# Performance work log

Measured on AMD Instinct MI355X. Metric: run time of the kernel, lower is better.

## Reference

```python
"""Hybrid streaming-encoder residual block (DEPTH layers), chunk-causal.

Per layer: pre-RMSNorm -> ONE combined input projection whose columns are
partitioned into two parallel head groups (Hymba-style):
  group A: RG-LRU channel groups (width-4 causal depthwise conv + real-gated
           linear recurrence, GeLU output gate)
  group B: chunked band attention (own chunk + 8 previous chunks) with QK-norm
           and a learned clipped relative-position bias per head
Each group output is RMS-normalised with its own gain, the groups are
concatenated and mixed by ONE output projection, then added to the residual.
Then pre-RMSNorm squared-ReLU MLP, then a Gemma-3n style per-layer input
embedding: residual += sigmoid(W_g rmsnorm(residual)) * (W_p p[i]).

Inputs:
  x (BATCH, SEQ, D_MODEL) float32, p (DEPTH, BATCH, SEQ, PLE_DIM) float32,
  all parameters stacked over a leading DEPTH axis.
Output: (BATCH, SEQ, D_MODEL).
"""
import jax, jax.numpy as jnp
from jax import lax

D_MODEL = 1024
BATCH = 8
SEQ = 8192
DEPTH = 1

CHUNK = 64
PLE_DIM = 256
MIX_WIDTH = D_MODEL
LRU_WIDTH = MIX_WIDTH // 2
LRU_BLOCKS = 8
LRU_BLOCK_W = LRU_WIDTH // LRU_BLOCKS
LRU_C = 8.0
CONV_W = 4
ATTN_WIDTH = MIX_WIDTH - LRU_WIDTH
HEAD_DIM = 64
N_HEADS = ATTN_WIDTH // HEAD_DIM
LEFT_CHUNKS = 8
BAND = (LEFT_CHUNKS + 1) * CHUNK
MAX_REL = 256
D_FF = 4 * D_MODEL
EPS = 1e-6
NEG_INF = -1e30
IN_WIDTH = 2 * LRU_WIDTH + 3 * ATTN_WIDTH


def rms_norm(x, g):
    xf = x.astype(jnp.float32)
    y = xf * lax.rsqrt(jnp.mean(xf * xf, axis=-1, keepdims=True) + EPS)
    return (y * g.astype(jnp.float32)).astype(x.dtype)


def causal_depthwise_conv(x, w, b):
    s_len = x.shape[1]
    xp = jnp.pad(x, ((0, 0), (CONV_W - 1, 0), (0, 0)))
    y = xp[:, 0:s_len] * w[0]
    for tap in range(1, CONV_W):
        y = y + xp[:, tap:tap + s_len] * w[tap]
    return y + b


def block_diag_linear(x, w, b):
    bsz, s_len, _ = x.shape
    xb = x.reshape(bsz, s_len, LRU_BLOCKS, LRU_BLOCK_W)
    y = jnp.einsum("bsnc,ncd->bsnd", xb, w)
    return y.reshape(bsz, s_len, LRU_WIDTH) + b


def rg_lru(x, w_r, b_r, w_i, b_i, lam):
    xf = x.astype(jnp.float32)
    r = jax.nn.sigmoid(block_diag_linear(xf, w_r.astype(jnp.float32), b_r.astype(jnp.float32)))
    i = jax.nn.sigmoid(block_diag_linear(xf, w_i.astype(jnp.float32), b_i.astype(jnp.float32)))
    log_a = -LRU_C * r * jax.nn.softplus(-lam.astype(jnp.float32))
    a = jnp.exp(log_a)
    mult = jnp.sqrt(jnp.maximum(-jnp.expm1(2.0 * log_a), 0.0))
    u = mult * (i * xf)

    def combine(left, right):
        a1, b1 = left
        a2, b2 = right
        return a1 * a2, a2 * b1 + b2

    _, h = lax.associative_scan(combine, (a, u), axis=1)
    return h.astype(x.dtype)


def chunk_band_attention(q, k, v, bias, key_valid):
    s_len = q.shape[0]
    n_chunks = s_len // CHUNK
    qc = q.reshape(n_chunks, CHUNK, N_HEADS, HEAD_DIM)
    pad = ((LEFT_CHUNKS, 0), (0, 0), (0, 0), (0, 0))
    kp = jnp.pad(k.reshape(n_chunks, CHUNK, N_HEADS, HEAD_DIM), pad)
    vp = jnp.pad(v.reshape(n_chunks, CHUNK, N_HEADS, HEAD_DIM), pad)
    band_idx = jnp.arange(n_chunks)[:, None] + jnp.arange(LEFT_CHUNKS + 1)[None, :]
    kb = kp[band_idx].reshape(n_chunks, BAND, N_HEADS, HEAD_DIM)
    vb = vp[band_idx].reshape(n_chunks, BAND, N_HEADS, HEAD_DIM)
    scores = jnp.einsum("nqhd,nkhd->nhqk", qc, kb).astype(jnp.float32) * (HEAD_DIM ** -0.5)
    scores = scores + bias[None]
    scores = jnp.where(key_valid[:, None, None, :], scores, NEG_INF)
    probs = jax.nn.softmax(scores, axis=-1).astype(v.dtype)
    out = jnp.einsum("nhqk,nkhd->nqhd", probs, vb)
    return out.reshape(s_len, N_HEADS, HEAD_DIM)


def setup_inputs(seed: int = 0) -> dict:
    key = jax.random.key(seed)
    ks = jax.random.split(key, 24)
    f32 = jnp.float32

    def nrm(k, shape, scale):
        return jax.random.normal(k, shape, f32) * scale

    def gain(k, shape):
        return 1.0 + 0.02 * jax.random.normal(k, shape, f32)

    a0 = jax.random.uniform(ks[9], (DEPTH, LRU_WIDTH), f32, minval=0.9, maxval=0.999)
    s0 = a0 ** (1.0 / LRU_C)
    lru_lambda = jnp.log(s0) - jnp.log1p(-s0)
    return {
        "x": jax.random.normal(ks[0], (BATCH, SEQ, D_MODEL), f32),
        "p": jax.random.normal(ks[1], (DEPTH, BATCH, SEQ, PLE_DIM), f32),
        "norm_mix_g": gain(ks[2], (DEPTH, D_MODEL)),
        "w_in": nrm(ks[3], (DEPTH, D_MODEL, IN_WIDTH), D_MODEL ** -0.5),
        "conv_w": nrm(ks[4], (DEPTH, CONV_W, LRU_WIDTH), CONV_W ** -0.5),
        "conv_b": nrm(ks[5], (DEPTH, LRU_WIDTH), 0.02),
        "w_rg": nrm(ks[6], (DEPTH, LRU_BLOCKS, LRU_BLOCK_W, LRU_BLOCK_W), LRU_BLOCK_W ** -0.5),
        "b_rg": nrm(ks[7], (DEPTH, LRU_WIDTH), 0.02),
        "w_ig": nrm(ks[8], (DEPTH, LRU_BLOCKS, LRU_BLOCK_W, LRU_BLOCK_W), LRU_BLOCK_W ** -0.5),
        "b_ig": nrm(ks[10], (DEPTH, LRU_WIDTH), 0.02),
        "lru_lambda": lru_lambda,
        "q_norm_g": gain(ks[11], (DEPTH, HEAD_DIM)),
        "k_norm_g": gain(ks[12], (DEPTH, HEAD_DIM)),
        "rel_bias": nrm(ks[13], (DEPTH, N_HEADS, 2 * MAX_REL + 1), 0.1),
        "out_norm_lru_g": gain(ks[14], (DEPTH, LRU_WIDTH)),
        "out_norm_attn_g": gain(ks[15], (DEPTH, ATTN_WIDTH)),
        "w_out": nrm(ks[16], (DEPTH, MIX_WIDTH, D_MODEL), MIX_WIDTH ** -0.5),
        "norm_mlp_g": gain(ks[17], (DEPTH, D_MODEL)),
        "w_up": nrm(ks[18], (DEPTH, D_MODEL, D_FF), D_MODEL ** -0.5),
        "w_down": nrm(ks[19], (DEPTH, D_FF, D_MODEL), D_FF ** -0.5),
        "norm_ple_g": gain(ks[20], (DEPTH, D_MODEL)),
        "w_ple_gate": nrm(ks[21], (DEPTH, D_MODEL, D_MODEL), D_MODEL ** -0.5),
        "w_ple_proj": nrm(ks[22], (DEPTH, PLE_DIM, D_MODEL), PLE_DIM ** -0.5),
    }


def reference(x, p, norm_mix_g, w_in, conv_w, conv_b, w_rg, b_rg, w_ig, b_ig,
              lru_lambda, q_norm_g, k_norm_g, rel_bias, out_norm_lru_g,
              out_norm_attn_g, w_out, norm_mlp_g, w_up, w_down, norm_ple_g,
              w_ple_gate, w_ple_proj):
    bsz, s_len, _ = x.shape
    n_chunks = s_len // CHUNK

    q_in_chunk = jnp.arange(CHUNK)[:, None]
    k_in_band = jnp.arange(BAND)[None, :]
    rel = q_in_chunk + LEFT_CHUNKS * CHUNK - k_in_band
    rel_idx = jnp.clip(rel, -MAX_REL, MAX_REL) + MAX_REL
    key_chunk = jnp.arange(n_chunks)[:, None] - LEFT_CHUNKS + (jnp.arange(BAND) // CHUNK)[None, :]
    key_valid = key_chunk >= 0

    splits = [LRU_WIDTH, 2 * LRU_WIDTH, 2 * LRU_WIDTH + ATTN_WIDTH,
              2 * LRU_WIDTH + 2 * ATTN_WIDTH]

    h = x
    for i in range(DEPTH):
        u = rms_norm(h, norm_mix_g[i])
        proj = u @ w_in[i]
        x_lru, g_lru, q, k, v = jnp.split(proj, splits, axis=-1)

        x_lru = causal_depthwise_conv(x_lru, conv_w[i], conv_b[i])
        y_lru = rg_lru(x_lru, w_rg[i], b_rg[i], w_ig[i], b_ig[i], lru_lambda[i])
        y_lru = y_lru * jax.nn.gelu(g_lru)

        q = rms_norm(q.reshape(bsz, s_len, N_HEADS, HEAD_DIM), q_norm_g[i])
        k = rms_norm(k.reshape(bsz, s_len, N_HEADS, HEAD_DIM), k_norm_g[i])
        v = v.reshape(bsz, s_len, N_HEADS, HEAD_DIM)
        bias = rel_bias[i][:, rel_idx].astype(jnp.float32)
        y_attn = lax.map(lambda qkv: chunk_band_attention(qkv[0], qkv[1], qkv[2], bias, key_valid),
                         (q, k, v))
        y_attn = y_attn.reshape(bsz, s_len, ATTN_WIDTH)

        merged = jnp.concatenate([rms_norm(y_lru, out_norm_lru_g[i]),
                                  rms_norm(y_attn, out_norm_attn_g[i])], axis=-1)
        h = h + merged @ w_out[i]

        u = rms_norm(h, norm_mlp_g[i])
        h = h + jnp.square(jax.nn.relu(u @ w_up[i])) @ w_down[i]

        gate = jax.nn.sigmoid(rms_norm(h, norm_ple_g[i]) @ w_ple_gate[i])
        h = h + gate * (p[i] @ w_ple_proj[i])
    return h
```

## Files before the change

### kernel.hip

```cpp
#include <hip/hip_runtime.h>
#include <hip/hip_cooperative_groups.h>
#include <cstdio>
#include <cstdint>
namespace cg = cooperative_groups;
__device__ __forceinline__ int lane_id_v() { int l; asm volatile("v_mbcnt_lo_u32_b32 %0, -1, 0\n\tv_mbcnt_hi_u32_b32 %0, -1, %0" : "=v"(l)); return l; }
namespace pg8 {
#define PG8_LAS __attribute__((address_space(3)))
typedef unsigned short bf16_t;
typedef short bf16x8 __attribute__((ext_vector_type(8)));
typedef float f32x4 __attribute__((ext_vector_type(4)));
typedef unsigned u32x4 __attribute__((ext_vector_type(4)));
constexpr int BM = 256, BK = 64, HALF = 128, HTB = HALF * BK * 2  , STAGE_BYTES = 8 * HTB, NXCD = 8, WGM = 8;

__host__ __device__ __forceinline__ int lds_byte(int r, int c) { const int st = (r >> 4) * 2 + (c >> 5), rr = r & 15, cc = c & 31, ob = rr * 64 + cc * 2; return st * 1024 + (ob ^ (((ob >> 9) & 1) << 5)); }
__host__ __device__ __forceinline__ void stage_rc(int b, int& R, int& C) { const int st = b / 1024, sb = b % 1024, swz = sb ^ (((sb >> 9) & 1) << 5); R = (st >> 1) * 16 + swz / 64; C = (st & 1) * 32 + (swz % 64) / 2; }
__host__ __device__ __forceinline__ int perm32(int rho) { const int n = rho >> 4, i = rho & 15; return 8 * (i >> 2) + 4 * n + (i & 3); }

struct Unit { int pm, pn; };
struct Gemm { const bf16_t* A; const bf16_t* Bt; int M, N, K; };

struct StaticOrder {
    int nM, nN, nwg, G, c, rev;
    __host__ __device__ void init(int M, int N, int G_, int c_, int rev_ = 0) { nM = M / BM; nN = N / BM; nwg = nM * nN; G = G_; c = c_; rev = rev_; }
    __host__ __device__ bool next(int i, Unit& u) const {
        const int cnt = (nwg - c + G - 1) / G; if (i < 0 || i >= cnt) return false;
        const long L = (long)(rev ? cnt - 1 - i : i) * G + c;
        int wgid = (int)L; { const int q = nwg / NXCD, r = nwg % NXCD, xcd = wgid % NXCD, off = wgid / NXCD; wgid = (xcd < r ? xcd * (q + 1) : r * (q + 1) + (xcd - r) * q) + off; }
        const int nig = WGM * nN, gid = wgid / nig, fm = gid * WGM, gsz = (nM - fm) < WGM ? (nM - fm) : WGM;
        u.pm = fm + ((wgid % nig) % gsz); u.pn = (wgid % nig) / gsz; return true;
    }
    __device__ __forceinline__ void a_ready(const Unit&) const {}
    __device__ __forceinline__ void done(const Unit&) const {}
};

__device__ __forceinline__ unsigned cvt_pk_bf16(float lo, float hi) { unsigned r; asm volatile("v_cvt_pk_bf16_f32 %0, %1, %2" : "=v"(r) : "v"(lo), "v"(hi)); return r; }
typedef float f32x2 __attribute__((ext_vector_type(2)));
template <class Epi, class Sched, bool ALIGN_EPI = false, bool SP2 = false, bool EPI2 = false>
__device__ __forceinline__ void gemm_phase(PG8_LAS unsigned char* lds, const Gemm g, const Sched& S, const Epi& E, const int wave_u) {
    int tid_ = wave_u * 64 + lane_id_v(); asm volatile("" : "+v"(tid_));
    const int tid = tid_, wid = __builtin_amdgcn_readfirstlane(tid >> 6), lane = tid & 63, wr = wid >> 2, wc = wid & 3, fr = lane & 15, fq = lane >> 4;
    const int K = g.K, nt = K / BK;
    unsigned voffA[2], voffB[2];
#pragma unroll
    for (int i = 0; i < 2; ++i) { int R, C; stage_rc(tid * 16 + i * 8192, R, C); const int Rp = Epi::PERM ? perm32(R & 31) : (R & 31); const int Rb = Epi::HEADMAP ? (64 * (R >> 5) + Rp) : ((R & ~31) + Rp);
        voffA[i] = (unsigned)(R * K + C) * 2u; voffB[i] = (unsigned)(Rb * K + C) * 2u; }
    const size_t kstep = (size_t)(BK * 2);
    const size_t hstep = (size_t)HALF * K * 2;
    const size_t hstepB = Epi::HEADMAP ? (size_t)32 * K * 2 : hstep;
    const size_t tstep = 2 * hstep;
    const unsigned ldsw = (unsigned)wid * 1024u;
    const int aoff = lds_byte(wr * 64 + fr, fq * 8), boff = lds_byte(wc * 32 + fr, fq * 8);
#define PG8_SA(b, h) (((b) * 2 + (h)) * HTB)
#define PG8_SB(b, h) ((4 + (b) * 2 + (h)) * HTB)
#define PG8_STAGE(bufoff, gbase, voff) do { _Pragma("unroll") for (int _i = 0; _i < 2; ++_i) \
        __builtin_amdgcn_global_load_lds((const unsigned*)((const char*)(gbase) + (voff)[_i]), (PG8_LAS unsigned*)(lds + (bufoff) + ldsw + _i * 8192), 16, 0, 0); } while (0)
#define PG8_LDA(dst, b, h) do { _Pragma("unroll") for (int m = 0; m < 4; ++m) _Pragma("unroll") for (int k = 0; k < 2; ++k) dst[m][k] = *(const PG8_LAS bf16x8*)(lds + PG8_SA(b, h) + aoff + m * 2048 + k * 1024); } while (0)
#define PG8_LDB(dst, b, h) do { _Pragma("unroll") for (int n = 0; n < 2; ++n) _Pragma("unroll") for (int k = 0; k < 2; ++k) dst[n][k] = *(const PG8_LAS bf16x8*)(lds + PG8_SB(b, h) + boff + n * 2048 + k * 1024); } while (0)
#define PG8_MMA(ai, bj, At, Bt) do { __builtin_amdgcn_s_setprio(1); _Pragma("unroll") for (int m = 0; m < 4; ++m) _Pragma("unroll") for (int n = 0; n < 2; ++n) _Pragma("unroll") for (int k = 0; k < 2; ++k) \
        acc[ai][bj][m][n] = __builtin_amdgcn_mfma_f32_16x16x32_bf16(Bt[n][k], At[m][k], acc[ai][bj][m][n], 0, 0, 0); __builtin_amdgcn_s_setprio(0); } while (0)
#define PG8_WAIT_V(n) asm volatile("s_waitcnt vmcnt(" #n ")" ::: "memory")
#define PG8_WAIT_L(n) asm volatile("s_waitcnt lgkmcnt(" #n ")" ::: "memory")
#define PG8_BAR __builtin_amdgcn_s_barrier()
#define PG8_SCHED __builtin_amdgcn_sched_barrier(0)
    Unit cur, nxt; int ui = 0;
    if (!S.next(0, cur)) return;
    f32x4 acc[2][2][4][2];
#pragma unroll
    for (int a = 0; a < 2; ++a)
#pragma unroll
        for (int b = 0; b < 2; ++b)
#pragma unroll
            for (int m = 0; m < 4; ++m)
#pragma unroll
                for (int n = 0; n < 2; ++n) acc[a][b][m][n] = (f32x4){0.f, 0.f, 0.f, 0.f};
    bf16x8 At[4][2], B0[2][2], B1[2][2];
    const char* cA = (const char*)g.A + (size_t)cur.pm * tstep; const char* cB = (const char*)g.Bt + (size_t)cur.pn * tstep;
    S.a_ready(cur);
    if constexpr (SP2) {
        PG8_STAGE(PG8_SB(0, 0), cB, voffB); PG8_STAGE(PG8_SB(0, 1), cB + hstepB, voffB); PG8_STAGE(PG8_SA(0, 0), cA, voffA); PG8_STAGE(PG8_SA(0, 1), cA + hstep, voffA);
        if (wr == 1) PG8_BAR;
        PG8_WAIT_V(2); PG8_BAR;
        PG8_STAGE(PG8_SB(1, 0), cB + kstep, voffB); PG8_STAGE(PG8_SA(1, 0), cA + kstep, voffA); PG8_STAGE(PG8_SB(1, 1), cB + hstepB + kstep, voffB);
        PG8_WAIT_V(6); PG8_BAR;
    } else {
        PG8_STAGE(PG8_SB(0, 0), cB, voffB); PG8_STAGE(PG8_SA(0, 0), cA, voffA); PG8_STAGE(PG8_SB(0, 1), cB + hstepB, voffB); PG8_STAGE(PG8_SA(0, 1), cA + hstep, voffA);
        if (wr == 1) PG8_BAR;
        PG8_WAIT_V(4); PG8_BAR;
        PG8_STAGE(PG8_SB(1, 0), cB + kstep, voffB); PG8_STAGE(PG8_SA(1, 0), cA + kstep, voffA); PG8_STAGE(PG8_SB(1, 1), cB + hstepB + kstep, voffB);
        PG8_WAIT_V(6); PG8_BAR;
    }
    for (;;) {
        const bool has_next = S.next(ui + 1, nxt);
        const char* nA = has_next ? (const char*)g.A + (size_t)nxt.pm * tstep : cA; const char* nB = has_next ? (const char*)g.Bt + (size_t)nxt.pn * tstep : cB;
#pragma nounroll
        for (int t = 0; t < nt; t += 2) {
            const bool last = (t == nt - 2);
            const char* a1 = cA + (size_t)(t + 1) * kstep;
            const char* a2 = last ? nA : cA + (size_t)(t + 2) * kstep; const char* b2 = last ? nB : cB + (size_t)(t + 2) * kstep;
            const char* a3 = a2 + kstep; const char* b3 = b2 + kstep;
            if (last && has_next) S.a_ready(nxt);
            if constexpr (SP2) {
            PG8_LDB(B0, 0, 0); PG8_LDB(B1, 0, 1); PG8_SCHED; PG8_LDA(At, 0, 0); PG8_STAGE(PG8_SA(1, 1), a1 + hstep, voffA);
            PG8_WAIT_V(8); PG8_WAIT_L(0); PG8_BAR; PG8_MMA(0, 0, At, B0); PG8_MMA(0, 1, At, B1); PG8_BAR; PG8_SCHED;
            PG8_LDA(At, 0, 1); PG8_STAGE(PG8_SB(0, 0), b2, voffB); PG8_STAGE(PG8_SB(0, 1), b2 + hstepB, voffB); PG8_STAGE(PG8_SA(0, 0), a2, voffA);
            PG8_WAIT_V(8); PG8_WAIT_L(0); PG8_BAR; PG8_MMA(1, 0, At, B0); PG8_MMA(1, 1, At, B1); PG8_BAR; PG8_SCHED;
            PG8_LDB(B0, 1, 0); PG8_LDB(B1, 1, 1); PG8_SCHED; PG8_LDA(At, 1, 0); PG8_STAGE(PG8_SA(0, 1), a2 + hstep, voffA);
            PG8_WAIT_V(8); PG8_WAIT_L(0); PG8_BAR; PG8_MMA(0, 0, At, B0); PG8_MMA(0, 1, At, B1); PG8_BAR; PG8_SCHED;
            PG8_LDA(At, 1, 1); PG8_STAGE(PG8_SB(1, 0), b3, voffB); PG8_STAGE(PG8_SB(1, 1), b3 + hstepB, voffB); PG8_STAGE(PG8_SA(1, 0), a3, voffA);
            PG8_WAIT_V(8); PG8_WAIT_L(0); PG8_BAR; PG8_MMA(1, 0, At, B0); PG8_MMA(1, 1, At, B1); PG8_BAR; PG8_SCHED;
// ... 481 lines not shown
        const int row0 = u.pm * 256 + wr * 64 + fr, col0 = u.pn * 256 + wc * 32 + 8 * fq;
        u32x4 H[8][2], P[8][2]; float RS[8];
#define EF_LD(g) do { const int row_ = row0 + ((g) >> 2) * 128 + ((g) & 3) * 16; const size_t off_ = (size_t)row_ * DM_ + col0; RS[g] = rstd[row_]; \
        _Pragma("unroll") for (int bj = 0; bj < 2; ++bj) { H[g][bj] = *(const u32x4*)(hb + off_ + bj * 128); P[g][bj] = *(const u32x4*)(pp + off_ + bj * 128); } } while (0)
        EF_LD(0); EF_LD(1); EF_LD(2); EF_LD(3);
        asm volatile("" ::: "memory");
#pragma unroll
        for (int g = 0; g < 8; ++g) { const int ai = g >> 2, m = g & 3; const size_t off = (size_t)(row0 + ai * 128 + m * 16) * DM_ + col0; const float rs = rsqf_(RS[g] * (1.f / DM_) + EPS_);
#pragma unroll
            for (int bj = 0; bj < 2; ++bj) { const u32x4 hw = H[g][bj], pw = P[g][bj];
                const f32x4 a0 = acc[ai][bj][m][0] * rs, a1 = acc[ai][bj][m][1] * rs;
                f32x4 o0, o1;
                o0[0] = bflo(hw.x) + sigm(a0[0]) * bflo(pw.x); o0[1] = bfhi(hw.x) + sigm(a0[1]) * bfhi(pw.x); o0[2] = bflo(hw.y) + sigm(a0[2]) * bflo(pw.y); o0[3] = bfhi(hw.y) + sigm(a0[3]) * bfhi(pw.y);
                o1[0] = bflo(hw.z) + sigm(a1[0]) * bflo(pw.z); o1[1] = bfhi(hw.z) + sigm(a1[1]) * bfhi(pw.z); o1[2] = bflo(hw.w) + sigm(a1[2]) * bflo(pw.w); o1[3] = bfhi(hw.w) + sigm(a1[3]) * bfhi(pw.w);
                *(f32x4*)(out + off + bj * 128) = o0; *(f32x4*)(out + off + bj * 128 + 4) = o1; }
            if (g + 4 < 8) { EF_LD(g + 4); }
            asm volatile("" ::: "memory"); }
#undef EF_LD
    }
};

struct EpiMidPP {
    u32x4* park;
    __device__ __forceinline__ void operator()(const f32x4 (&acc)[2][2][4][2], const pg8::Unit& u, int wr, int wc, int fr, int fq) const {
        asm volatile("" : "+v"(fr), "+v"(fq));
        const unsigned pko_ = (unsigned)((wr * 4 + wc) * 64 + fq * 16 + fr);
#pragma unroll
        for (int ai = 0; ai < 2; ++ai)
#pragma unroll
            for (int m = 0; m < 4; ++m)
#pragma unroll
                for (int bj = 0; bj < 2; ++bj) { const f32x4 v0 = acc[ai][bj][m][0], v1 = acc[ai][bj][m][1];
                    u32x4 w; w.x = cvtpk(v0[0], v0[1]); w.y = cvtpk(v0[2], v0[3]); w.z = cvtpk(v1[0], v1[1]); w.w = cvtpk(v1[2], v1[3]);
                    park[pko_ + (unsigned)((((ai * 4 + m) * 2 + bj) * 8) * 64)] = w; }
    }
};
struct EpiFinalC {
    const bf16_t* hb; float* out; const float* rstd; const u32x4* park;
    __device__ __forceinline__ void operator()(const f32x4 (&acc)[2][2][4][2], const pg8::Unit& u, int wr, int wc, int fr, int fq) const {
        asm volatile("" : "+v"(fr), "+v"(fq));
        const int row0 = u.pm * 256 + wr * 64 + fr, col0 = u.pn * 256 + wc * 32 + 8 * fq;
        const unsigned pko_ = (unsigned)((wr * 4 + wc) * 64 + fq * 16 + fr);
        u32x4 H[8][2], P[8][2]; float RS[8];
#define EF_LD(g) do { const int row_ = row0 + ((g) >> 2) * 128 + ((g) & 3) * 16; const size_t off_ = (size_t)row_ * DM_ + col0; RS[g] = rstd[row_]; \
        _Pragma("unroll") for (int bj = 0; bj < 2; ++bj) { H[g][bj] = *(const u32x4*)(hb + off_ + bj * 128); P[g][bj] = park[pko_ + (unsigned)((((g) * 2 + bj) * 8) * 64)]; } } while (0)
        EF_LD(0); EF_LD(1); EF_LD(2); EF_LD(3);
        asm volatile("" ::: "memory");
#pragma unroll
        for (int g = 0; g < 8; ++g) { const int ai = g >> 2, m = g & 3; const size_t off = (size_t)(row0 + ai * 128 + m * 16) * DM_ + col0; const float rs = rsqf_(RS[g] * (1.f / DM_) + EPS_);
#pragma unroll
            for (int bj = 0; bj < 2; ++bj) { const u32x4 hw = H[g][bj], pw = P[g][bj];
                const f32x4 a0 = acc[ai][bj][m][0] * rs, a1 = acc[ai][bj][m][1] * rs;
                f32x4 o0, o1;
                o0[0] = bflo(hw.x) + sigm(a0[0]) * bflo(pw.x); o0[1] = bfhi(hw.x) + sigm(a0[1]) * bfhi(pw.x); o0[2] = bflo(hw.y) + sigm(a0[2]) * bflo(pw.y); o0[3] = bfhi(hw.y) + sigm(a0[3]) * bfhi(pw.y);
                o1[0] = bflo(hw.z) + sigm(a1[0]) * bflo(pw.z); o1[1] = bfhi(hw.z) + sigm(a1[1]) * bfhi(pw.z); o1[2] = bflo(hw.w) + sigm(a1[2]) * bflo(pw.w); o1[3] = bfhi(hw.w) + sigm(a1[3]) * bfhi(pw.w);
                *(f32x4*)(out + off + bj * 128) = o0; *(f32x4*)(out + off + bj * 128 + 4) = o1; }
            if (g + 4 < 8) { EF_LD(g + 4); }
            asm volatile("" ::: "memory"); }
#undef EF_LD
    }
};

__device__ __forceinline__ void p0_transpose_item(const float* W, int K, int N, bf16_t* WT, const float* ks0, const float* ks1, int ksplit, LAS float* scr, int item, int lane) {
    const int nblk = N / 32, kb = item / nblk, nb = item % nblk, k0 = 64 * kb, n0 = 32 * nb;
#pragma unroll 8
    for (int i = 0; i < 32; ++i) { const int kk = 2 * i + (lane >> 5), k = k0 + kk; float s = 1.f; if (ks0) s = (k < ksplit) ? ks0[k] : ks1[k - ksplit];
        scr[kk * 33 + (lane & 31)] = W[(size_t)k * N + n0 + (lane & 31)] * s; }
    asm volatile("s_waitcnt lgkmcnt(0)" ::: "memory");
    const int c = lane & 7;
#pragma unroll
    for (int j = 0; j < 4; ++j) { const int n = (lane >> 3) + 8 * j; const LAS float* s = scr + (8 * c) * 33 + n;
        u32x4 o; o.x = cvtpk(s[0 * 33], s[1 * 33]); o.y = cvtpk(s[2 * 33], s[3 * 33]); o.z = cvtpk(s[4 * 33], s[5 * 33]); o.w = cvtpk(s[6 * 33], s[7 * 33]);
        *(u32x4*)(WT + (size_t)(n0 + n) * K + k0 + 8 * c) = o; }
    asm volatile("s_waitcnt lgkmcnt(0)" ::: "memory");
}
__device__ __forceinline__ void attn_phase(LAS unsigned char* lds, const bf16_t* PROJ, const bf16_t* VT, const float* gq, const float* gk, const float* rb, bf16_t* MERGED, int vcu, int G, const int wave_u) {
    int tid_ = wave_u * 64 + lane_id_v(); asm volatile("" : "+v"(tid_));
    const int tid = tid_, lane = tid & 63, h = __builtin_amdgcn_readfirstlane(tid >> 6), ql = lane & 31, hi = lane >> 5;
    LAS float* SQ = (LAS float*)lds;
    LAS float* EXT = (LAS float*)(lds + 2048) + h * 640;
    float mq = wave_max(fabsf(gq[lane])), mk = wave_max(fabsf(gk[lane])); float mb = -1e30f;
    for (int i = lane; i < 513; i += 64) mb = fmaxf(mb, rb[h * 513 + i]);
    mb = wave_max(mb);
    const float mshift = (8.f * mq * mk + mb) * LOG2E;
    const float cconst = rb[h * 513 + 512] * LOG2E - mshift;
    for (int i = lane; i < 640; i += 64) { int rel = i - 64; rel = rel > 256 ? 256 : (rel < -256 ? -256 : rel); EXT[i] = rb[h * 513 + rel + 256] * LOG2E - mshift; }
    asm volatile("s_waitcnt lgkmcnt(0)" ::: "memory");
    __syncthreads();
    for (int unit = vcu; unit < NUNIT_ATT; unit += G) {
        const int b = unit >> 7, n = unit & 127; const long tok0 = (long)b * SEQ_ + n * 64;
        bf16x8 qf[2][4];
        { const bf16_t* qp = PROJ + (tok0 + ql) * PJW + 1024 + h * 64 + hi * 8;
#pragma unroll
          for (int qb = 0; qb < 2; ++qb)
#pragma unroll
              for (int d0 = 0; d0 < 4; ++d0) qf[qb][d0] = *(const bf16x8*)(qp + (long)qb * 32 * PJW + d0 * 16); }
        f32x16 o[2][2];
#pragma unroll
        for (int a = 0; a < 2; ++a)
#pragma unroll
            for (int c = 0; c < 2; ++c)
#pragma unroll
                for (int r = 0; r < 16; ++r) o[a][c][r] = 0.f;
        float lsum[2] = {0.f, 0.f};
        f32x16 CC;
#pragma unroll
        for (int r = 0; r < 16; ++r) CC[r] = cconst;
        asm volatile("" : "+v"(CC));
        const int it0 = (n < 8) ? 2 * (8 - n) : 0;
        const bf16_t* kbase = PROJ + (tok0 - 512 + ql) * PJW + 1536 + h * 64 + hi * 8;
        const bf16_t* vbase = VT + (long)(h * 64 + ql) * T_ + (tok0 - 512) + 8 * hi;
        bf16x8 kn[4], vn[2][2];
#define LOADKV(IT) do { const bf16_t* kp_ = kbase + (long)(IT) * 32 * PJW; const bf16_t* vp_ = vbase + (IT) * 32; \
        _Pragma("unroll") for (int d0 = 0; d0 < 4; ++d0) kn[d0] = *(const bf16x8*)(kp_ + d0 * 16); \
        _Pragma("unroll") for (int db = 0; db < 2; ++db) _Pragma("unroll") for (int ks = 0; ks < 2; ++ks) vn[db][ks] = *(const bf16x8*)(vp_ + (long)db * 32 * T_ + ks * 16); } while (0)
        LOADKV(it0);
        for (int it = it0; it < 18; ++it) {
            bf16x8 kf[4], vf[2][2];
#pragma unroll
            for (int d0 = 0; d0 < 4; ++d0) kf[d0] = kn[d0];
#pragma unroll
            for (int db = 0; db < 2; ++db)
#pragma unroll
                for (int ks = 0; ks < 2; ++ks) vf[db][ks] = vn[db][ks];
            { const int itn = (it + 1 < 18) ? it + 1 : it; LOADKV(itn); }
            const bool tab = (it >= 8);
#pragma unroll
            for (int qb = 0; qb < 2; ++qb) {
                f32x16 s;
                if (tab) { const LAS float* e = EXT + (576 + 32 * qb + ql - 32 * it - 4 * hi); f32x16 cin;
#pragma unroll
                    for (int r = 0; r < 16; ++r) cin[r] = e[-((r & 3) + 8 * (r >> 2))];
                    s = MFMA32(kf[0], qf[qb][0], cin); }
                else s = MFMA32(kf[0], qf[qb][0], CC);
#pragma unroll
                for (int d0 = 1; d0 < 4; ++d0) s = MFMA32(kf[d0], qf[qb][d0], s);
                float ps = 0.f;
#pragma unroll
                for (int r = 0; r < 16; ++r) { s[r] = ex2(s[r]); ps += s[r]; }
                lsum[qb] += ps;
                bf16x8 pk[2];
#pragma unroll
                for (int ks = 0; ks < 2; ++ks) { u32x4 w; w.x = cvtpk(s[8 * ks], s[8 * ks + 1]); w.y = cvtpk(s[8 * ks + 2], s[8 * ks + 3]); w.z = cvtpk(s[8 * ks + 4], s[8 * ks + 5]); w.w = cvtpk(s[8 * ks + 6], s[8 * ks + 7]);
                    pk[ks] = __builtin_bit_cast(bf16x8, w); }
#pragma unroll
                for (int db = 0; db < 2; ++db)
#pragma unroll
                    for (int ks = 0; ks < 2; ++ks) o[db][qb] = MFMA32(vf[db][ks], pk[ks], o[db][qb]);
            }
        }
#undef LOADKV
        float inv[2], sq[2];
#pragma unroll
        for (int qb = 0; qb < 2; ++qb) { float l = lsum[qb]; l += __shfl_xor(l, 32); inv[qb] = 1.f / l; float q2 = 0.f;
#pragma unroll
            for (int db = 0; db < 2; ++db)
#pragma unroll
                for (int r = 0; r < 16; ++r) { const float v = o[db][qb][r] * inv[qb]; o[db][qb][r] = v; q2 += v * v; }
            q2 += __shfl_xor(q2, 32); sq[qb] = q2;
            if (hi == 0) SQ[h * 64 + 32 * qb + ql] = q2; }
        asm volatile("s_waitcnt lgkmcnt(0)" ::: "memory");
        __syncthreads();
#pragma unroll
        for (int qb = 0; qb < 2; ++qb) { float tot = 0.f;
#pragma unroll
            for (int hh = 0; hh < 8; ++hh) tot += SQ[hh * 64 + 32 * qb + ql];
            const float rstd = rsqf_(tot * (1.f / 512.f) + EPS_);
            bf16_t* op = MERGED + (tok0 + 32 * qb + ql) * DM_ + 512 + h * 64 + 4 * hi;
#pragma unroll
            for (int db = 0; db < 2; ++db)
#pragma unroll
                for (int r4 = 0; r4 < 4; ++r4) { u32x2 w; w.x = cvtpk(o[db][qb][4 * r4] * rstd, o[db][qb][4 * r4 + 1] * rstd); w.y = cvtpk(o[db][qb][4 * r4 + 2] * rstd, o[db][qb][4 * r4 + 3] * rstd);
                    *(u32x2*)(op + 32 * db + 8 * r4) = w; } }
        __syncthreads();
    }
}

template <bool PASS2>
__device__ __forceinline__ void lru_unit(LAS unsigned char* lds, int unit, const bf16_t* PROJ, const bf16_t* WGT, const float* conv_w, const float* conv_b, const float* b_rg, const float* b_ig,
                                         const float* lam, f32x2* SUMM, bf16_t* MERGED, const int wave_u) {
    int tid_ = wave_u * 64 + lane_id_v(); asm volatile("" : "+v"(tid_));
    const int tid = tid_, lane = tid & 63, w = __builtin_amdgcn_readfirstlane(tid >> 6), ql = lane & 31, hi = lane >> 5;
    const int b = unit >> 5, seg = unit & 31; const long tok0 = (long)b * SEQ_ + seg * 256;
    LAS bf16_t* XC = (LAS bf16_t*)lds + w * (64 * 72);
    LAS bf16_t* YT = (LAS bf16_t*)(lds + 73728);
    const int chc = 64 * w + lane;
    const float cw0 = conv_w[chc], cw1 = conv_w[512 + chc], cw2 = conv_w[1024 + chc], cw3 = conv_w[1536 + chc], cbv = conv_b[chc];
    float brg[2], big[2], sp[2];
#pragma unroll
    for (int nb = 0; nb < 2; ++nb) { const int ch = 64 * w + 32 * nb + ql; brg[nb] = b_rg[ch]; big[nb] = b_ig[ch];
        sp[nb] = -8.f * LOG2E * log1pf(expf(-lam[ch])); }
    float carry[2] = {0.f, 0.f}, ptot[2] = {1.f, 1.f};
    if (PASS2) {
#pragma unroll
        for (int nb = 0; nb < 2; ++nb) { float c = 0.f; const f32x2* sp_ = SUMM + (size_t)(b * 32) * 512 + 64 * w + 32 * nb + ql;
            for (int s0 = 0; s0 < seg; s0 += 8) { f32x2 v[8];
#pragma unroll
                for (int j = 0; j < 8; ++j) v[j] = (s0 + j < seg) ? sp_[(size_t)(s0 + j) * 512] : (f32x2){1.f, 0.f};
#pragma unroll
                for (int j = 0; j < 8; ++j) c = v[j].x * c + v[j].y; }
            carry[nb] = c; }
    }
#pragma nounroll
    for (int st = 0; st < 4; ++st) {
        const long t0 = tok0 + 64 * st;
        {
            const bf16_t* xp = PROJ + t0 * PJW + chc;
            float x1 = 0.f, x2 = 0.f, x3 = 0.f;
            if (seg != 0 || st != 0) { x1 = bf2f(xp[-1 * PJW]); x2 = bf2f(xp[-2 * PJW]); x3 = bf2f(xp[-3 * PJW]); }
#pragma unroll 16
            for (int t = 0; t < 64; ++t) { const float xv = bf2f(xp[(long)t * PJW]); const float xc = cbv + cw0 * x3 + cw1 * x2 + cw2 * x1 + cw3 * xv;
                XC[t * 72 + lane] = (bf16_t)(cvtpk(xc, 0.f) & 0xffffu); x3 = x2; x2 = x1; x1 = xv; }
        }
        asm volatile("s_waitcnt lgkmcnt(0)" ::: "memory");
#pragma unroll
        for (int nb = 0; nb < 2; ++nb) {
            bf16x8 wrf[4], wif[4];
// ... 81 lines not shown
    bf16_t* XN = (bf16_t*)(ws + WS_XN); bf16_t* PP = (bf16_t*)(ws + WS_PP); bf16_t* PB = (bf16_t*)(ws + WS_PB);
    bf16_t* PROJ = (bf16_t*)(ws + WS_PROJ); bf16_t* VT = (bf16_t*)(ws + WS_VT); bf16_t* MERGED = (bf16_t*)(ws + WS_MERGED); bf16_t* ACT = (bf16_t*)(ws + WS_ACT);

    for (int rep_ = 0; rep_ < 1 + ((PROBE_MASK >> 0) & 1); ++rep_) {
        LAS float* scr = (LAS float*)(lds + wave * 16384);
        const int gw = vcu * NWAVES + wave, NGW = G * NWAVES;
        constexpr int I_IN = 16 * 80, I_OUT = 16 * 32, I_UP = 16 * 128, I_DN = 64 * 32, I_PG = 16 * 32, I_PP = 4 * 32;
        constexpr int NITEMS = I_IN + I_OUT + I_UP + I_DN + I_PG + I_PP;
        for (int it = gw; it < NITEMS; it += NGW) {
            int r = it;
            if (r < I_IN) { p0_transpose_item(args.in[3], 1024, 2560, WT_IN, nullptr, nullptr, 0, scr, r, lane); continue; } r -= I_IN;
            if (r < I_OUT) { p0_transpose_item(args.in[16], 1024, 1024, WT_OUT, args.in[14], args.in[15], 512, scr, r, lane); continue; } r -= I_OUT;
            if (r < I_UP) { p0_transpose_item(args.in[18], 1024, 4096, WT_UP, args.in[17], args.in[17], 1 << 30, scr, r, lane); continue; } r -= I_UP;
            if (r < I_DN) { p0_transpose_item(args.in[19], 4096, 1024, WT_DN, nullptr, nullptr, 0, scr, r, lane); continue; } r -= I_DN;
            if (r < I_PG) { p0_transpose_item(args.in[21], 1024, 1024, WT_PG, args.in[20], args.in[20], 1 << 30, scr, r, lane); continue; } r -= I_PG;
            p0_transpose_item(args.in[22], 256, 1024, WT_PP, nullptr, nullptr, 0, scr, r, lane);
        }
        for (int i = bx * NTHR + tid; i < T_; i += G * NTHR) { RSTD1[i] = 0.f; RSTD2[i] = 0.f; }
        for (int i = bx * NTHR + tid; i < 65536; i += G * NTHR) { const int k = i & 63, n = (i >> 6) & 63, blk = (i >> 12) & 7, gate = i >> 15;
            const float v = (gate ? args.in[8] : args.in[6])[blk * 4096 + k * 64 + n]; WGT[i] = (bf16_t)(cvtpk(v, 0.f) & 0xffffu); }
        const float* g1 = args.in[2];
        f32x4 gv[4];
#pragma unroll
        for (int j = 0; j < 4; ++j) gv[j] = *((const f32x4*)g1 + lane + 64 * j);
        for (int m = gw; m < T_; m += NGW) {
            const f32x4* xr = (const f32x4*)(x + (size_t)m * DM_) + lane; f32x4 v[4]; float s = 0.f;
#pragma unroll
            for (int j = 0; j < 4; ++j) { v[j] = __builtin_nontemporal_load(xr + 64 * j); s += (v[j].x * v[j].x + v[j].y * v[j].y) + (v[j].z * v[j].z + v[j].w * v[j].w); }
            const float rstd = rsqf_(wave_sum(s) * (1.f / DM_) + EPS_);
            u32x2* o8 = (u32x2*)(XN + (size_t)m * DM_) + lane;
#pragma unroll
            for (int j = 0; j < 4; ++j) { const f32x4 y = v[j] * gv[j] * rstd; u32x2 w; w.x = cvtpk(y.x, y.y); w.y = cvtpk(y.z, y.w); o8[64 * j] = w; }
            const f32x4 pv = __builtin_nontemporal_load((const f32x4*)(p + (size_t)m * PLE_) + lane); u32x2 pw; pw.x = cvtpk(pv.x, pv.y); pw.y = cvtpk(pv.z, pv.w);
            *((u32x2*)(PB + (size_t)m * PLE_) + lane) = pw;
        }
    }
    grid.sync();
    if (threadIdx.x == 0) MISC[2] = xb_add(&bar.bar[XB_XCNT(bar.x)], 1u);
    int cid = bx, vcu2 = vcu;
#define CENSUS_IDS() do { \
    if (threadIdx.x == 0) { unsigned okc = 1u; \
        for (unsigned j = 0; j < 16; ++j) { const unsigned c_ = xb_ld(&bar.bar[XB_XCNT(j)]); okc &= (j < 8 ? (c_ == (unsigned)G / 8u) : (c_ == 0u)) ? 1u : 0u; } \
        MISC[3] = (okc && (G % 8 == 0)) ? 1u : 0u; } \
    __syncthreads(); \
    { const bool okmap = MISC[3] != 0u; \
      cid = __builtin_amdgcn_readfirstlane(okmap ? (int)(MISC[2] * 8u + bar.x) : bx); \
      vcu2 = __builtin_amdgcn_readfirstlane(okmap ? (int)(bar.x * (unsigned)(G / 8) + MISC[2]) : vcu); } } while (0)
#if 0
    if (threadIdx.x == 0) { unsigned okc = 1u;
        for (unsigned j = 0; j < 16; ++j) { const unsigned c_ = xb_ld(&bar.bar[XB_XCNT(j)]); okc &= (j < 8 ? (c_ == (unsigned)G / 8u) : (c_ == 0u)) ? 1u : 0u; }
        MISC[3] = (okc && (G % 8 == 0)) ? 1u : 0u; }
    __syncthreads();
    const bool okmap = MISC[3] != 0u;
    const int cid = __builtin_amdgcn_readfirstlane(okmap ? (int)(MISC[2] * 8u + bar.x) : bx);
    const int vcu2 = __builtin_amdgcn_readfirstlane(okmap ? (int)(bar.x * (unsigned)(G / 8) + MISC[2]) : vcu);
#endif
    for (int rep_ = 0; rep_ < 1 + ((PROBE_MASK >> 1) & 1); ++rep_) {
        { pg8::Gemm g{XN, WT_IN, T_, 2048, 1024}; pg8::StaticOrder S; S.init(T_, 2048, G, cid); EpiProj E{PROJ, args.in[11], args.in[12]};
          pg8::gemm_phase<EpiProj, pg8::StaticOrder, PG8_ALIGN, PG8_SP2>(lds, g, S, E, wave); }
        { pg8::Gemm g{WT_IN + (size_t)2048 * 1024, XN, 512, T_, 1024}; pg8::StaticOrder S; S.init(512, T_, G, cid); EpiVT E{VT};
          pg8::gemm_phase<EpiVT, pg8::StaticOrder, PG8_ALIGN, PG8_SP2>(lds, g, S, E, wave); }
    }
    xcd_barrier(bar);
    CENSUS_IDS();
    for (int rep_ = 0; rep_ < 1 + ((PROBE_MASK >> 2) & 1); ++rep_)
    attn_phase(lds, PROJ, VT, args.in[11]  , args.in[12], args.in[13], MERGED, vcu2, G, wave);
    for (int rep_ = 0; rep_ < 1 + ((PROBE_MASK >> 3) & 1); ++rep_)
    for (int unit = vcu2; unit < NUNIT_LRU; unit += G)
        lru_unit<false>(lds, unit, PROJ, WGT, args.in[4], args.in[5], args.in[7], args.in[9], args.in[10], SUMM, MERGED, wave);
    xcd_barrier(bar);
    for (int rep_ = 0; rep_ < 1 + ((PROBE_MASK >> 4) & 1); ++rep_)
    for (int unit = vcu2; unit < NUNIT_LRU; unit += G)
        lru_unit<true>(lds, unit, PROJ, WGT, args.in[4], args.in[5], args.in[7], args.in[9], args.in[10], SUMM, MERGED, wave);
    xcd_barrier(bar);
#if RES_BF16
    { pg8::Gemm g{MERGED, WT_OUT, T_, 1024, 1024}; pg8::StaticOrder S; S.init(T_, 1024, G, cid); EpiRes4 E{x, XN, RSTD1};
      pg8::gemm_phase<EpiRes4, pg8::StaticOrder, PG8_ALIGN, PG8_SP2>(lds, g, S, E, wave); }
#else
    for (int rep_ = ((PROBE_MASK >> 5) & 1) ? 0 : 1; rep_ < 2; ++rep_)
    { pg8::Gemm g{MERGED, WT_OUT, T_, 1024, 1024}; pg8::StaticOrder S; S.init(T_, 1024, G, cid); EpiRes E{x, out, XN, rep_ ? RSTD1 : (float*)(ws + WS_DUMMY), 0xFFFF};
      pg8::gemm_phase<EpiRes, pg8::StaticOrder, PG8_ALIGN, PG8_SP2>(lds, g, S, E, wave); }
#endif
    xcd_barrier(bar);
    for (int rep_ = 0; rep_ < 1 + ((PROBE_MASK >> 6) & 1); ++rep_) { pg8::Gemm g{XN, WT_UP, T_, 4096, 1024}; pg8::StaticOrder S; S.init(T_, 4096, G, cid, 1); EpiUp E{ACT, RSTD1};
      pg8::gemm_phase<EpiUp, pg8::StaticOrder, PG8_ALIGN, PG8_SP2, (PROBE_MASK >> 9) & 1>(lds, g, S, E, wave); }
    xcd_barrier(bar);
#if RES_BF16
    { pg8::Gemm g{ACT, WT_DN, T_, 1024, 4096}; pg8::StaticOrder S; S.init(T_, 1024, G, cid); EpiRes6 E{XN, RSTD2};
      pg8::gemm_phase<EpiRes6, pg8::StaticOrder, PG8_ALIGN, PG8_SP2>(lds, g, S, E, wave); }
#else
    for (int rep_ = ((PROBE_MASK >> 7) & 1) ? 0 : 1; rep_ < 2; ++rep_)
    { pg8::Gemm g{ACT, WT_DN, T_, 1024, 4096}; pg8::StaticOrder S; S.init(T_, 1024, G, cid);
      EpiRes E{out, rep_ ? out : (float*)(ws + WS_END), XN, rep_ ? RSTD2 : (float*)(ws + WS_DUMMY), rep_ ? 0xFFFF : 0x7FFF};
      pg8::gemm_phase<EpiRes, pg8::StaticOrder, PG8_ALIGN, PG8_SP2>(lds, g, S, E, wave); }
#endif
    xcd_barrier(bar);
#if RES_BF16
    { pg8::StaticOrder S; S.init(T_, 1024, G, cid, 1); EpiMidPP EM{(u32x4*)(ws + WS_PP) + (size_t)bx * 8192}; EpiFinalC EF{XN, out, RSTD2, (const u32x4*)(ws + WS_PP) + (size_t)bx * 8192};
      pg8::gemm_phase_ple<EpiMidPP, EpiFinalC, pg8::StaticOrder>(lds, PB, WT_PP, XN, WT_PG, S, EM, EF, wave); }
#else
    for (int rep_ = ((PROBE_MASK >> 8) & 1) ? 0 : 1; rep_ < 2; ++rep_)
    { pg8::Gemm g{XN, WT_PG, T_, 1024, 1024}; pg8::StaticOrder S; S.init(T_, 1024, G, cid); EpiFinal E{out, rep_ ? out : (float*)ACT, PP, RSTD2};
      pg8::gemm_phase<EpiFinal, pg8::StaticOrder, PG8_ALIGN, PG8_SP2>(lds, g, S, E, wave); }
#endif
}

#undef tid
#undef lane
extern "C" void kernel_launch(void* const* d_in, const int* in_sizes, int n_in, void* d_out, int out_size, void* d_ws, size_t ws_size, hipStream_t stream) {
    static int grid = 0;
    if (grid == 0) {
        if (n_in != 23 || in_sizes[0] != T_ * DM_ || out_size != T_ * DM_ || ws_size < WS_END) { fprintf(stderr, "kernel_launch: unexpected shapes (n_in %d, in0 %d, out %d, ws %zu)\n", n_in, n_in > 0 ? in_sizes[0] : -1, out_size, ws_size); grid = -1; return; }
        int dev = 0, cus = 0, per_cu = 0;
        (void)hipGetDevice(&dev); (void)hipDeviceGetAttribute(&cus, hipDeviceAttributeMultiprocessorCount, dev);
        (void)hipFuncSetAttribute((const void*)fwd_megakernel, hipFuncAttributeMaxDynamicSharedMemorySize, LDS_BYTES);
        if (hipOccupancyMaxActiveBlocksPerMultiprocessor(&per_cu, (const void*)fwd_megakernel, NTHR, LDS_BYTES) != hipSuccess || per_cu < 1) per_cu = 1;
        (void)hipGetLastError();
        grid = cus * per_cu;
        if (grid > 256) grid = 256;
        fprintf(stderr, "kernel_launch: cus %d per_cu %d grid %d\n", cus, per_cu, grid);
    }
    if (grid < 0) return;
    Args a{};
    for (int i = 0; i < 23; ++i) a.in[i] = (const float*)d_in[i];
    a.out = (float*)d_out; a.ws = (unsigned char*)d_ws;
    void* kargs[] = {&a};
    hipError_t e = hipLaunchCooperativeKernel((const void*)fwd_megakernel, dim3(grid), dim3(NTHR), kargs, LDS_BYTES, stream);
    if (e != hipSuccess) fprintf(stderr, "kernel_launch: cooperative launch failed: %s (grid %d)\n", hipGetErrorString(e), grid);
}
```

Measured before the change: 2.080 ms.

## Stage band-attention K/V through swizzled LDS and drop reversed GEMM tile order

```diff
diff --git a/kernel.hip b/kernel.hip
--- a/kernel.hip
+++ b/kernel.hip
@@ -20,11 +20,10 @@
 struct Gemm { const bf16_t* A; const bf16_t* Bt; int M, N, K; };
 
 struct StaticOrder {
-    int nM, nN, nwg, G, c, rev;
-    __host__ __device__ void init(int M, int N, int G_, int c_, int rev_ = 0) { nM = M / BM; nN = N / BM; nwg = nM * nN; G = G_; c = c_; rev = rev_; }
+    int nM, nN, nwg, G, c;
+    __host__ __device__ void init(int M, int N, int G_, int c_) { nM = M / BM; nN = N / BM; nwg = nM * nN; G = G_; c = c_; }
     __host__ __device__ bool next(int i, Unit& u) const {
-        const int cnt = (nwg - c + G - 1) / G; if (i < 0 || i >= cnt) return false;
-        const long L = (long)(rev ? cnt - 1 - i : i) * G + c;
+        const long L = (long)i * G + c; if (L >= nwg) return false;
         int wgid = (int)L; { const int q = nwg / NXCD, r = nwg % NXCD, xcd = wgid % NXCD, off = wgid / NXCD; wgid = (xcd < r ? xcd * (q + 1) : r * (q + 1) + (xcd - r) * q) + off; }
         const int nig = WGM * nN, gid = wgid / nig, fm = gid * WGM, gsz = (nM - fm) < WGM ? (nM - fm) : WGM;
         u.pm = fm + ((wgid % nig) % gsz); u.pn = (wgid % nig) / gsz; return true;
@@ -672,9 +671,8 @@
     float mq = wave_max(fabsf(gq[lane])), mk = wave_max(fabsf(gk[lane])); float mb = -1e30f;
     for (int i = lane; i < 513; i += 64) mb = fmaxf(mb, rb[h * 513 + i]);
     mb = wave_max(mb);
-    const float mshift = (8.f * mq * mk + mb) * LOG2E;
-    const float cconst = rb[h * 513 + 512] * LOG2E - mshift;
-    for (int i = lane; i < 640; i += 64) { int rel = i - 64; rel = rel > 256 ? 256 : (rel < -256 ? -256 : rel); EXT[i] = rb[h * 513 + rel + 256] * LOG2E - mshift; }
+    const float c512 = rb[h * 513 + 512]; (void)mq; (void)mk; (void)mb;
+    for (int i = lane; i < 640; i += 64) { int rel = i - 64; rel = rel > 256 ? 256 : (rel < -256 ? -256 : rel); EXT[639 - i] = (rb[h * 513 + rel + 256] - c512) * LOG2E; }
     asm volatile("s_waitcnt lgkmcnt(0)" ::: "memory");
     __syncthreads();
     for (int unit = vcu; unit < NUNIT_ATT; unit += G) {
@@ -693,36 +691,41 @@
 #pragma unroll
                 for (int r = 0; r < 16; ++r) o[a][c][r] = 0.f;
         float lsum[2] = {0.f, 0.f};
-        f32x16 CC;
-#pragma unroll
-        for (int r = 0; r < 16; ++r) CC[r] = cconst;
-        asm volatile("" : "+v"(CC));
         const int it0 = (n < 8) ? 2 * (8 - n) : 0;
-        const bf16_t* kbase = PROJ + (tok0 - 512 + ql) * PJW + 1536 + h * 64 + hi * 8;
-        const bf16_t* vbase = VT + (long)(h * 64 + ql) * T_ + (tok0 - 512) + 8 * hi;
-        bf16x8 kn[4], vn[2][2];
+        const bf16_t* kbase = PROJ + (tok0 - 512) * PJW + 1536 + h * 64;
+        const bf16_t* vbase = VT + (long)(h * 64) * T_ + (tok0 - 512);
+        const unsigned kgo = (unsigned)((lane >> 3) * PJW + (lane & 7) * 8), vgo = (unsigned)((lane >> 2) * T_ + (lane & 3) * 8);
+        LAS unsigned char* kv = lds + 24576 + h * 8192;
+        const unsigned wk = (unsigned)((lane >> 3) * 128 + (((lane & 7) ^ (lane >> 3)) * 16));
+        const unsigned wv = (unsigned)(4096 + (lane >> 2) * 64 + (((lane & 3) ^ ((lane >> 3) & 3)) * 16));
+        const unsigned rkb = (unsigned)(ql * 128), rks = (unsigned)(ql & 7), rvb = (unsigned)(4096 + ql * 64), rvs = (unsigned)((ql >> 1) & 3);
+        bf16x8 kn[4], vn[4];
 #define LOADKV(IT) do { const bf16_t* kp_ = kbase + (long)(IT) * 32 * PJW; const bf16_t* vp_ = vbase + (IT) * 32; \
-        _Pragma("unroll") for (int d0 = 0; d0 < 4; ++d0) kn[d0] = *(const bf16x8*)(kp_ + d0 * 16); \
-        _Pragma("unroll") for (int db = 0; db < 2; ++db) _Pragma("unroll") for (int ks = 0; ks < 2; ++ks) vn[db][ks] = *(const bf16x8*)(vp_ + (long)db * 32 * T_ + ks * 16); } while (0)
+        _Pragma("unroll") for (int i = 0; i < 4; ++i) { kn[i] = *(const bf16x8*)(kp_ + (kgo + (unsigned)(i * 8 * PJW))); vn[i] = *(const bf16x8*)(vp_ + (vgo + (unsigned)(i * 16 * T_))); } } while (0)
         LOADKV(it0);
         for (int it = it0; it < 18; ++it) {
+#pragma unroll
+            for (int i = 0; i < 4; ++i) { *(LAS bf16x8*)(kv + wk + i * 1024) = kn[i]; *(LAS bf16x8*)(kv + wv + i * 1024) = vn[i]; }
+            { const int itn = (it + 1 < 18) ? it + 1 : it; LOADKV(itn); }
             bf16x8 kf[4], vf[2][2];
 #pragma unroll
-            for (int d0 = 0; d0 < 4; ++d0) kf[d0] = kn[d0];
+            for (int d0 = 0; d0 < 4; ++d0) kf[d0] = *(const LAS bf16x8*)(kv + rkb + (((unsigned)(2 * d0 + hi) ^ rks) * 16));
 #pragma unroll
             for (int db = 0; db < 2; ++db)
 #pragma unroll
-                for (int ks = 0; ks < 2; ++ks) vf[db][ks] = vn[db][ks];
-            { const int itn = (it + 1 < 18) ? it + 1 : it; LOADKV(itn); }
+                for (int ks = 0; ks < 2; ++ks) vf[db][ks] = *(const LAS bf16x8*)(kv + rvb + db * 2048 + (((unsigned)(2 * ks + hi) ^ rvs) * 16));
             const bool tab = (it >= 8);
 #pragma unroll
             for (int qb = 0; qb < 2; ++qb) {
                 f32x16 s;
-                if (tab) { const LAS float* e = EXT + (576 + 32 * qb + ql - 32 * it - 4 * hi); f32x16 cin;
-#pragma unroll
-                    for (int r = 0; r < 16; ++r) cin[r] = e[-((r & 3) + 8 * (r >> 2))];
+                if (tab) { const LAS float* e = EXT + (63 - 32 * qb - ql + 32 * it + 4 * hi); f32x16 cin;
+#pragma unroll
+                    for (int r = 0; r < 16; ++r) cin[r] = e[(r & 3) + 8 * (r >> 2)];
                     s = MFMA32(kf[0], qf[qb][0], cin); }
-                else s = MFMA32(kf[0], qf[qb][0], CC);
+                else { f32x16 z_;
+#pragma unroll
+                    for (int r = 0; r < 16; ++r) z_[r] = 0.f;
+                    s = MFMA32(kf[0], qf[qb][0], z_); }
 #pragma unroll
                 for (int d0 = 1; d0 < 4; ++d0) s = MFMA32(kf[d0], qf[qb][d0], s);
                 float ps = 0.f;
@@ -970,7 +973,7 @@
       pg8::gemm_phase<EpiRes, pg8::StaticOrder, PG8_ALIGN, PG8_SP2>(lds, g, S, E, wave); }
 #endif
     xcd_barrier(bar);
-    for (int rep_ = 0; rep_ < 1 + ((PROBE_MASK >> 6) & 1); ++rep_) { pg8::Gemm g{XN, WT_UP, T_, 4096, 1024}; pg8::StaticOrder S; S.init(T_, 4096, G, cid, 1); EpiUp E{ACT, RSTD1};
+    for (int rep_ = 0; rep_ < 1 + ((PROBE_MASK >> 6) & 1); ++rep_) { pg8::Gemm g{XN, WT_UP, T_, 4096, 1024}; pg8::StaticOrder S; S.init(T_, 4096, G, cid); EpiUp E{ACT, RSTD1};
       pg8::gemm_phase<EpiUp, pg8::StaticOrder, PG8_ALIGN, PG8_SP2, (PROBE_MASK >> 9) & 1>(lds, g, S, E, wave); }
     xcd_barrier(bar);
 #if RES_BF16
@@ -984,7 +987,7 @@
 #endif
     xcd_barrier(bar);
 #if RES_BF16
-    { pg8::StaticOrder S; S.init(T_, 1024, G, cid, 1); EpiMidPP EM{(u32x4*)(ws + WS_PP) + (size_t)bx * 8192}; EpiFinalC EF{XN, out, RSTD2, (const u32x4*)(ws + WS_PP) + (size_t)bx * 8192};
+    { pg8::StaticOrder S; S.init(T_, 1024, G, cid); EpiMidPP EM{(u32x4*)(ws + WS_PP) + (size_t)bx * 8192}; EpiFinalC EF{XN, out, RSTD2, (const u32x4*)(ws + WS_PP) + (size_t)bx * 8192};
       pg8::gemm_phase_ple<EpiMidPP, EpiFinalC, pg8::StaticOrder>(lds, PB, WT_PP, XN, WT_PG, S, EM, EF, wave); }
 #else
     for (int rep_ = ((PROBE_MASK >> 8) & 1) ? 0 : 1; rep_ < 2; ++rep_)
```

Result: no change. 2.039 ms (-2.0%).
